# Kernel optimization log

Hardware: AMD Instinct MI355X
Metric: run time of the kernel (lower is better)

## Reference

```python
import math
import jax, jax.numpy as jnp
from jax import lax

D_MODEL = 1024
BATCH = 4
SEQ = 4096
DEPTH = 2
DEC_BATCH = 128
DEC_SEQ = 1
PAST_LEN = 2048
PAGE_SIZE = 128

HEAD_DIM = 64
N_NSA_HEADS = (D_MODEL // 2) // HEAD_DIM
N_NSA_KV = N_NSA_HEADS // 4
NSA_GROUP = N_NSA_HEADS // N_NSA_KV
N_GDN_HEADS = (D_MODEL // 2) // HEAD_DIM
NSA_WIDTH = N_NSA_HEADS * HEAD_DIM
GDN_WIDTH = N_GDN_HEADS * HEAD_DIM
MIX_WIDTH = NSA_WIDTH + GDN_WIDTH
KV_WIDTH = N_NSA_KV * HEAD_DIM
GDN_QKV = 3 * GDN_WIDTH
CMP_BLOCK = 32
SLC_BLOCK = 64
TOP_N = 16
N_LOCAL = 2
WINDOW = 512
Q_BLOCK = 128
GDN_CHUNK = 64
GDN_CONV = 4
FFN_CONV = 3
D_FF = ((8 * D_MODEL // 3 + 127) // 128) * 128
PLE_DIM = 256
LN_EPS = 1e-5
RMS_EPS = 1e-6
DN_ALPHA = (2 * DEPTH) ** 0.25
DN_BETA = (8 * DEPTH) ** -0.25
NEG = -1e30

C_Q = 0
C_KV = C_Q + NSA_WIDTH
C_WIN = C_KV + 4 * KV_WIDTH
C_GATE = C_WIN + 2 * KV_WIDTH
C_GQKV = C_GATE + 3 * N_NSA_HEADS
C_GA = C_GQKV + GDN_QKV
C_GB = C_GA + N_GDN_HEADS
C_GZ = C_GB + N_GDN_HEADS
IN_WIDTH = C_GZ + GDN_WIDTH
V_COLS = ((C_KV + KV_WIDTH, C_KV + 2 * KV_WIDTH), (C_KV + 3 * KV_WIDTH, C_WIN),
          (C_WIN + KV_WIDTH, C_GATE), (C_GQKV + 2 * GDN_WIDTH, C_GA))


def alibi_slopes():
    return 2.0 ** (-8.0 * jnp.arange(1, N_NSA_HEADS + 1, dtype=jnp.float32) / N_NSA_HEADS)


def layer_norm(x, g, b):
    xf = x.astype(jnp.float32)
    mu = xf.mean(-1, keepdims=True)
    var = jnp.square(xf - mu).mean(-1, keepdims=True)
    return ((xf - mu) * lax.rsqrt(var + LN_EPS) * g.astype(jnp.float32) + b.astype(jnp.float32)).astype(x.dtype)


def causal_dwconv(x, buf, w):
    xp = jnp.concatenate([buf.astype(x.dtype), x], axis=1)
    y = lax.conv_general_dilated(xp, w[:, None, :].astype(x.dtype), window_strides=(1,), padding='VALID',
                                 dimension_numbers=('NWC', 'WIO', 'NWC'), feature_group_count=x.shape[-1])
    return y, xp[:, -(w.shape[0] - 1):]


def compress_blocks(rows, pe, phi):
    B, Lp, Hk, D = rows.shape
    blk = rows.reshape(B, Lp // CMP_BLOCK, CMP_BLOCK, Hk, D) + pe[None, None, :, None, :]
    return jnp.einsum('bnhd,de->bnhe', blk.mean(axis=2), phi)


def nsa_block(q, q_pos, kc, vc, ks_blk, vs_blk):
    B, Tq, H, D = q.shape
    Nc, Ns = kc.shape[1], ks_blk.shape[2]
    qg = q.reshape(B, Tq, N_NSA_KV, NSA_GROUP, D)
    sl = alibi_slopes().reshape(N_NSA_KV, NSA_GROUP)
    scale = D ** -0.5
    qpf = q_pos.astype(jnp.float32)
    c_end = jnp.arange(Nc) * CMP_BLOCK + (CMP_BLOCK - 1)
    c_mid = jnp.arange(Nc, dtype=jnp.float32) * CMP_BLOCK + (CMP_BLOCK - 1) / 2
    c_mask = c_end[None, :] <= q_pos[:, None]
    s = jnp.einsum('btngd,bcnd->bngtc', qg, kc).astype(jnp.float32) * scale
    s = s - sl[None, :, :, None, None] * (qpf[:, None] - c_mid[None, :])[None, None, None]
    p = jax.nn.softmax(jnp.where(c_mask, s, NEG), axis=-1) * c_mask
    o_cmp = jnp.einsum('bngtc,bcnd->btngd', p.astype(vc.dtype), vc)
    imp = p.sum(axis=2).reshape(B, N_NSA_KV, Tq, Ns, SLC_BLOCK // CMP_BLOCK).sum(-1)
    blk = jnp.arange(Ns)
    cur = q_pos // SLC_BLOCK
    future = blk[None, :] > cur[:, None]
    forced = (blk[None, :] == 0) | (((cur[:, None] - blk[None, :]) < N_LOCAL) & ~future)
    score = jnp.where(future, -jnp.inf, jnp.where(forced, jnp.inf, imp))
    k_eff = min(TOP_N, Ns)
    _, idx = lax.top_k(score, k_eff)
    b_i = jnp.arange(B)[:, None, None, None]
    h_i = jnp.arange(N_NSA_KV)[None, :, None, None]
    kg = ks_blk[b_i, h_i, idx]
    vg = vs_blk[b_i, h_i, idx]
    tok = idx[..., None] * SLC_BLOCK + jnp.arange(SLC_BLOCK)
    dist = q_pos[None, None, :, None, None] - tok
    valid = dist >= 0
    s2 = jnp.einsum('btngd,bntksd->bngtks', qg, kg).astype(jnp.float32) * scale
    s2 = s2 - sl[None, :, :, None, None, None] * dist.astype(jnp.float32)[:, :, None]
    s2 = jnp.where(valid[:, :, None], s2, NEG).reshape(B, N_NSA_KV, NSA_GROUP, Tq, k_eff * SLC_BLOCK)
    p2 = jax.nn.softmax(s2, axis=-1).reshape(B, N_NSA_KV, NSA_GROUP, Tq, k_eff, SLC_BLOCK)
    o_slc = jnp.einsum('bngtks,bntksd->btngd', p2.astype(vg.dtype), vg)
    return o_cmp.reshape(B, Tq, H, D), o_slc.reshape(B, Tq, H, D)


def window_attend(q, q_pos, k, v, k_pos):
    B, NB, Tb, H, D = q.shape
    qg = q.reshape(B, NB, Tb, N_NSA_KV, NSA_GROUP, D)
    sl = alibi_slopes().reshape(N_NSA_KV, NSA_GROUP)
    s = jnp.einsum('bjtngd,bjsnd->bjngts', qg, k).astype(jnp.float32) * (D ** -0.5)
    dist = q_pos[:, :, None] - k_pos[:, None, :]
    mask = (dist >= 0) & (dist < WINDOW) & (k_pos[:, None, :] >= 0)
    s = s - sl[None, None, :, :, None, None] * dist.astype(jnp.float32)[None, :, None, None]
    p = jax.nn.softmax(jnp.where(mask[None, :, None, None], s, NEG), axis=-1)
    o = jnp.einsum('bjngts,bjsnd->bjtngd', p.astype(v.dtype), v)
    return o.reshape(B, NB, Tb, H, D)


def gated_delta_chunked(q, k, v, g, beta, S0):
    B, T, H, D = q.shape
    C = GDN_CHUNK
    Tp = -(-T // C) * C

    def prep(a):
        a = jnp.pad(a, [(0, 0), (0, Tp - T)] + [(0, 0)] * (a.ndim - 2))
        a = a.reshape((B, Tp // C, C) + a.shape[2:])
        return jnp.moveaxis(jnp.moveaxis(a, 3, 2), 1, 0)

    q, k, v, g, beta = prep(q), prep(k), prep(v), prep(g), prep(beta)
    gc = jnp.cumsum(g, axis=-1)
    ar = jnp.arange(C)
    diff = gc[..., :, None] - gc[..., None, :]
    dec_strict = jnp.exp(jnp.where(ar[:, None] > ar[None, :], diff, -jnp.inf))
    dec_incl = jnp.exp(jnp.where(ar[:, None] >= ar[None, :], diff, -jnp.inf))
    kb = k * beta[..., None]
    A = jnp.einsum('nbhid,nbhjd->nbhij', kb, k) * dec_strict + jnp.eye(C, dtype=jnp.float32)
    rhs = jnp.concatenate([v * beta[..., None], kb * jnp.exp(gc)[..., None]], axis=-1)
    X = lax.linalg.triangular_solve(A, rhs, left_side=True, lower=True)
    val, kcd = X[..., :D], X[..., D:]
    inner = jnp.einsum('nbhid,nbhjd->nbhij', q, k) * dec_incl
    qg = q * jnp.exp(gc)[..., None]
    glast = gc[..., -1]
    kend = k * jnp.exp(glast[..., None] - gc)[..., None]

    def step(S, xs):
        val_c, kcd_c, inner_c, qg_c, kend_c, gl = xs
        vn = val_c - jnp.einsum('bhcd,bhde->bhce', kcd_c, S)
        o = jnp.einsum('bhcd,bhde->bhce', qg_c, S) + jnp.einsum('bhij,bhje->bhie', inner_c, vn)
        S = S * jnp.exp(gl)[..., None, None] + jnp.einsum('bhcd,bhce->bhde', kend_c, vn)
        return S, o

    S, o = lax.scan(step, S0, (val, kcd, inner, qg, kend, glast))
    o = jnp.moveaxis(jnp.moveaxis(o, 0, 1), 2, 3).reshape(B, Tp, H, D)[:, :T]
    return o, S


def l2norm(x):
    return x * lax.rsqrt(jnp.sum(x * x, axis=-1, keepdims=True) + RMS_EPS)


def trunk_layer(x, p, kv_past, win_buf, gdn_state, gdn_buf, ffn_buf,
                w_in, nsa_pe, nsa_phi, gdn_conv_w, gdn_A_log, gdn_dt_bias, gdn_norm_w, w_out,
                ln_g, ln_b, ffn_w_up, ffn_conv_w, ffn_w_down, ple_w_proj, ple_w_gate):
    B, T, _ = x.shape
    H, Hk, D = N_NSA_HEADS, N_NSA_KV, HEAD_DIM
    f32 = jnp.float32
    past = 0 if kv_past is None else kv_past.shape[1]
    q_pos = past + jnp.arange(T, dtype=jnp.int32)
    h = x @ w_in
    q = h[..., C_Q:C_KV].reshape(B, T, H, D)
    kv_new = h[..., C_KV:C_WIN].reshape(B, T, 4, Hk, D)
    win_new = h[..., C_WIN:C_GATE].reshape(B, T, 2, Hk, D)
    gates = jax.nn.sigmoid(h[..., C_GATE:C_GQKV]).reshape(B, T, H, 3)
    kv_all = kv_new if kv_past is None else jnp.concatenate([kv_past.astype(kv_new.dtype), kv_new], axis=1)
    L = kv_all.shape[1]
    Lp = -(-L // SLC_BLOCK) * SLC_BLOCK
    kv_all = jnp.pad(kv_all, ((0, 0), (0, Lp - L), (0, 0), (0, 0), (0, 0)))
    kc = compress_blocks(kv_all[:, :, 0], nsa_pe[0], nsa_phi[0])
    vc = compress_blocks(kv_all[:, :, 1], nsa_pe[1], nsa_phi[1])
    sel = kv_all[:, :, 2:4].reshape(B, Lp // SLC_BLOCK, SLC_BLOCK, 2, Hk, D).transpose(3, 0, 4, 1, 2, 5)
    ks_blk, vs_blk = sel[0], sel[1]
    if T > Q_BLOCK and T % Q_BLOCK == 0:
        nb = T // Q_BLOCK
        o_cmp, o_slc = lax.map(lambda a: nsa_block(a[0], a[1], kc, vc, ks_blk, vs_blk),
                               (q.reshape(B, nb, Q_BLOCK, H, D).swapaxes(0, 1), q_pos.reshape(nb, Q_BLOCK)))
        o_cmp = o_cmp.swapaxes(0, 1).reshape(B, T, H, D)
        o_slc = o_slc.swapaxes(0, 1).reshape(B, T, H, D)
    else:
        o_cmp, o_slc = nsa_block(q, q_pos, kc, vc, ks_blk, vs_blk)
    if win_buf is None:
        nb = T // Q_BLOCK
        nw = WINDOW // Q_BLOCK + 1
        wp = jnp.pad(win_new, ((0, 0), (WINDOW, 0), (0, 0), (0, 0), (0, 0))).reshape(B, nb + nw - 1, Q_BLOCK, 2, Hk, D)
        wk = jnp.stack([wp[:, i:i + nb] for i in range(nw)], axis=2).reshape(B, nb, nw * Q_BLOCK, 2, Hk, D)
        k_pos = jnp.arange(nb)[:, None] * Q_BLOCK - WINDOW + jnp.arange(nw * Q_BLOCK)[None, :]
        o_win = window_attend(q.reshape(B, nb, Q_BLOCK, H, D), q_pos.reshape(nb, Q_BLOCK),
                              wk[:, :, :, 0], wk[:, :, :, 1], k_pos)
        new_win = win_new[:, -min(WINDOW, T):]
    else:
        wb = win_buf.shape[1]
        wk = jnp.concatenate([win_buf.astype(win_new.dtype), win_new], axis=1)
        k_pos = past - wb + jnp.arange(wb + T)
        o_win = window_attend(q[:, None], q_pos[None], wk[:, None, :, 0], wk[:, None, :, 1], k_pos[None])
# ... rest of the reference not shown
```

## Files before the change

### kernel.hip

```cpp
#define PROBE_DBL 0
#include <hip/hip_runtime.h>
#include <cstdio>
#include <cstdint>
namespace pg8 {
#define PG8_LAS __attribute__((address_space(3)))
typedef unsigned short bf16_t;
typedef short bf16x8 __attribute__((ext_vector_type(8)));
typedef float f32x4 __attribute__((ext_vector_type(4)));
typedef unsigned u32x4 __attribute__((ext_vector_type(4)));
constexpr int BM = 256, BK = 64, HALF = 128, HTB = HALF * BK * 2  , STAGE_BYTES = 8 * HTB, NXCD = 8, WGM = 8;

__host__ __device__ __forceinline__ int lds_byte(int r, int c) { const int st = (r >> 4) * 2 + (c >> 5), rr = r & 15, cc = c & 31, ob = rr * 64 + cc * 2; return st * 1024 + (ob ^ (((ob >> 9) & 1) << 5)); }
__host__ __device__ __forceinline__ void stage_rc(int b, int& R, int& C) { const int st = b / 1024, sb = b % 1024, swz = sb ^ (((sb >> 9) & 1) << 5); R = (st >> 1) * 16 + swz / 64; C = (st & 1) * 32 + (swz % 64) / 2; }
__host__ __device__ __forceinline__ int perm32(int rho) { const int n = rho >> 4, i = rho & 15; return 8 * (i >> 2) + 4 * n + (i & 3); }

struct Unit { int pm, pn; };
struct Gemm { const bf16_t* A; const bf16_t* Bt; int M, N, K; };

struct StaticOrder {
    int nM, nN, nwg, G, c;
    __host__ __device__ void init(int M, int N, int G_, int c_) { nM = M / BM; nN = N / BM; nwg = nM * nN; G = G_; c = c_; }
    __host__ __device__ bool next(int i, Unit& u) const {
        const long L = (long)i * G + c; if (L >= nwg) return false;
        int wgid = (int)L; { const int q = nwg / NXCD, r = nwg % NXCD, xcd = wgid % NXCD, off = wgid / NXCD; wgid = (xcd < r ? xcd * (q + 1) : r * (q + 1) + (xcd - r) * q) + off; }
// ... 210 lines not shown
constexpr size_t WS_GV = WS_GK + alup((size_t)MTOT * 512 * 4);
constexpr size_t WS_GG = WS_GV + alup((size_t)MTOT * 512 * 4);
constexpr size_t WS_GB = WS_GG + alup((size_t)MTOT * 8 * 4);
constexpr size_t WS_KCP = WS_GB + alup((size_t)MTOT * 8 * 4);
constexpr size_t WS_VCP = WS_KCP + alup((size_t)4 * 128 * 128 * 4);
constexpr size_t WS_KCS = WS_VCP + alup((size_t)4 * 128 * 128 * 4);
constexpr size_t WS_VCS = WS_KCS + alup((size_t)DB * 64 * 128 * 4);
constexpr size_t WS_KCB = WS_VCS + alup((size_t)DB * 64 * 128 * 4);
constexpr size_t WS_VCB = WS_KCB + alup((size_t)4 * 128 * 128 * 2);
constexpr size_t WS_SC = WS_VCB + alup((size_t)4 * 128 * 128 * 2);
constexpr size_t WS_OG = WS_SC + alup((size_t)MTOT * 8 * 4 * 4);
constexpr size_t WS_SMASK = WS_OG + alup((size_t)MPR * 512 * 4);
constexpr size_t WS_OCMP = WS_SMASK + alup((size_t)DB * 2 * 8);
constexpr size_t WS_PART = WS_OCMP + alup((size_t)DB * 2 * 256 * 4);
constexpr size_t WS_END = WS_PART + alup((size_t)DB * 2 * 25 * 264 * 4);
constexpr int CW_Q0 = 64, CW_Q1 = 128, CW_U0 = 192, CW_U1 = 256, CW_P0 = 320, CW_P1 = 384;
constexpr int CW_BAR = 4096;

constexpr int CTLB = 1024, RING_BYTES = 131072, MISC_OFF = 0, ARGS_OFF = 256, LDS_BYTES = 147456;

__device__ __forceinline__ float bf2f(bf16 v) { return __uint_as_float(((unsigned)v) << 16); }
__device__ __forceinline__ unsigned f2bf(float f) { unsigned u = __float_as_uint(f); return (u + 0x7fffu + ((u >> 16) & 1u)) >> 16; }
__device__ __forceinline__ unsigned pk2(float lo, float hi) { return f2bf(lo) | (f2bf(hi) << 16); }
__device__ __forceinline__ float wave_sum(float v) {
#pragma unroll
    for (int o = 1; o < 64; o <<= 1) v += __shfl_xor(v, o);
    return v;
}
__device__ __forceinline__ float wave_max(float v) {
#pragma unroll
    for (int o = 1; o < 64; o <<= 1) v = fmaxf(v, __shfl_xor(v, o));
    return v;
}
__device__ __forceinline__ void wave_lds_sync() { asm volatile("s_waitcnt lgkmcnt(0)" ::: "memory"); }
__device__ __forceinline__ float sigmoidf_(float x) { return 1.0f / (1.0f + __expf(-x)); }
__device__ __forceinline__ float siluf_(float x) { return x / (1.0f + __expf(-x)); }
__device__ __forceinline__ float softplusf_(float x) { return fmaxf(x, 0.f) + log1pf(__expf(-fabsf(x))); }

#define XB_TMO      128
#define XB_XCNT(j)  (256  + 64 * (j))
#define XB_XSUB(j)  (1280 + 64 * (j))
#define XB_XGEN(j)  (2304 + 64 * (j))
#define XB_TOP      3328
#define XB_TOPGEN   3392
#define XCD_BAR_WORDS 3456
#define XB_SPIN_CAP (1u << 18)
__device__ __forceinline__ unsigned xb_ld(unsigned* p)              { return __hip_atomic_load(p, __ATOMIC_RELAXED, __HIP_MEMORY_SCOPE_AGENT); }
__device__ __forceinline__ unsigned xb_add(unsigned* p, unsigned v) { return __hip_atomic_fetch_add(p, v, __ATOMIC_RELAXED, __HIP_MEMORY_SCOPE_AGENT); }
__device__ __forceinline__ unsigned xb_xcc_id() { return (unsigned)__builtin_amdgcn_s_getreg((3 << 11) | 20) & 0xFu; }
#define XB_SPIN(cond, bar) do { unsigned _sp = 0; while (cond) { __builtin_amdgcn_s_sleep(1); \
    if ((++_sp & 255u) == 0u) { if (xb_ld(&(bar)[XB_TMO])) break; if (_sp > XB_SPIN_CAP) { atomicAdd(&(bar)[XB_TMO], 1u); break; } } } } while (0)
__device__ __forceinline__ int xb_lane() { int ln; asm volatile("v_mbcnt_lo_u32_b32 %0, -1, 0\n\tv_mbcnt_hi_u32_b32 %0, -1, %0" : "=v"(ln)); return ln; }
struct XcdBarrier { unsigned* bar; unsigned x; volatile LAS unsigned* st; bool w0;   };
__device__ __forceinline__ XcdBarrier xcd_barrier_post(unsigned* bar, volatile LAS unsigned* st) {
    XcdBarrier b; b.bar = bar; b.x = xb_xcc_id(); b.st = st;
    if (threadIdx.x == 0) (void)xb_add(&bar[XB_XCNT(b.x)], 1u);
    return b;
}
__device__ __forceinline__ void xcd_barrier_complete(unsigned* bar, unsigned x, unsigned& nloc, unsigned& nx) {
    const unsigned G = gridDim.x * gridDim.y * gridDim.z;
    unsigned sum, cnt, mine, sp = 0u;
    for (;;) {
        sum = 0u; cnt = 0u; mine = 0u;
#pragma unroll
        for (unsigned j = 0; j < 16; ++j) { const unsigned c = xb_ld(&bar[XB_XCNT(j)]); sum += c; cnt += (c > 0u) ? 1u : 0u; mine = (j == x) ? c : mine; }
        if (sum == G) break;
// ... 291 lines not shown
    const float* SC = (const float*)(AWS + WS_SC);
    const bf16* H = (const bf16*)(AWS + WS_H); bf16* MIX = (bf16*)(AWS + WS_MIX);
    const float nw = ((const float*)AIN(I_GNW))[l * 64 + lane];
    LAS float* kb = wl; LAS float* qb = wl + 64;
    size_t o = (size_t)row0 * 512 + hh * 64 + lane;
    float nk = GK[o], nq = GQ[o], nv = GV[o], ng = SC[((size_t)row0 * 8 + hh) * 4], nb = SC[((size_t)row0 * 8 + hh) * 4 + 1], nz = bf2f(H[(size_t)row0 * HW + HGZ + hh * 64 + lane]);
    for (int s = 0; s < nsteps; ++s) {
        const int m = row0 + s;
        const float kv = nk, qv = nq, vv = nv, gv = ng, bv = nb, zv = nz;
        if (s + 1 < nsteps) { const size_t o2 = (size_t)(m + 1) * 512 + hh * 64 + lane;
            nk = GK[o2]; nq = GQ[o2]; nv = GV[o2]; ng = SC[((size_t)(m + 1) * 8 + hh) * 4]; nb = SC[((size_t)(m + 1) * 8 + hh) * 4 + 1]; nz = bf2f(H[(size_t)(m + 1) * HW + HGZ + hh * 64 + lane]); }
        wave_lds_sync(); kb[lane] = kv; qb[lane] = qv; wave_lds_sync();
        const float al = gv;
        float u0 = 0.f, u1 = 0.f, u2 = 0.f, u3 = 0.f;
#pragma unroll
        for (int d = 0; d < 64; d += 4) { const f32x4 k4 = *(const LAS f32x4*)(kb + d); u0 += k4[0] * S[d]; u1 += k4[1] * S[d + 1]; u2 += k4[2] * S[d + 2]; u3 += k4[3] * S[d + 3]; }
        const float u = (u0 + u1) + (u2 + u3);
        const float w = bv * (vv - al * u);
        float o0 = 0.f, o1 = 0.f, o2 = 0.f, o3 = 0.f;
#pragma unroll
        for (int d = 0; d < 64; d += 4) { const f32x4 k4 = *(const LAS f32x4*)(kb + d); const f32x4 q4 = *(const LAS f32x4*)(qb + d);
            S[d] = al * S[d] + k4[0] * w; S[d + 1] = al * S[d + 1] + k4[1] * w; S[d + 2] = al * S[d + 2] + k4[2] * w; S[d + 3] = al * S[d + 3] + k4[3] * w;
            o0 += q4[0] * S[d]; o1 += q4[1] * S[d + 1]; o2 += q4[2] * S[d + 2]; o3 += q4[3] * S[d + 3]; }
        const float ov = (o0 + o1) + (o2 + o3);
        const float ms = wave_sum(ov * ov) * (1.f / 64.f);
        MIX[(size_t)m * DM + 512 + hh * 64 + lane] = (bf16)f2bf(ov * rsqrtf(ms + RMS_EPS) * nw * siluf_(zv));
    }
}

__device__ __forceinline__ float quad_sum(float v) {
    const float t = v + __int_as_float(__builtin_amdgcn_mov_dpp(__float_as_int(v), 0xB1, 0xF, 0xF, true));
    return t + __int_as_float(__builtin_amdgcn_mov_dpp(__float_as_int(t), 0x4E, 0xF, 0xF, true));
}
constexpr int GC_NS = 16, GC_KQ = 0, GC_SC = GC_NS * 128, GC_V = GC_SC + GC_NS * 4, GC_BUF = GC_V + GC_NS * 16;
typedef float f32x2 __attribute__((ext_vector_type(2)));
__device__ __forceinline__ void gdn_chain4(const Ctx& c, int l, int b, int hh, int wq, LAS float* st, int lane) {
    const float* GQ = (const float*)(AWS + WS_GQ); const float* GK = (const float*)(AWS + WS_GK); const float* GV = (const float*)(AWS + WS_GV); const float* SC = (const float*)(AWS + WS_SC);
    float* OG = (float*)(AWS + WS_OG);
    const int j = lane & 3, ec = lane >> 2, e = wq * 16 + ec;
    const size_t row0 = (size_t)b * SEQ;
    f32x2 S2[8];
#pragma unroll
    for (int i = 0; i < 8; ++i) S2[i] = (f32x2){0.f, 0.f};
    f32x4 kq[8], scv, vv;
    const int w31 = lane & 31;
    const float* kqsrc = ((w31 < 16) ? GK : GQ) + hh * 64 + 4 * (w31 & 15);
    float* ogp = OG + (row0 + j) * 512 + hh * 64 + e;
#define GC_GLOAD(s0_) do { _Pragma("unroll") for (int x = 0; x < 8; ++x) kq[x] = *(const f32x4*)(kqsrc + (row0 + (s0_) + 2 * x + (lane >> 5)) * 512); \
        scv = *(const f32x4*)(SC + ((row0 + (s0_) + (lane & 15)) * 8 + hh) * 4); vv = *(const f32x4*)(GV + (row0 + (s0_) + (lane >> 2)) * 512 + hh * 64 + wq * 16 + 4 * (lane & 3)); } while (0)
#define GC_LSTORE(buf_) do { LAS float* bb_ = st + (buf_) * GC_BUF; _Pragma("unroll") for (int x = 0; x < 8; ++x) *(LAS f32x4*)(bb_ + GC_KQ + (2 * x + (lane >> 5)) * 128 + 4 * w31) = kq[x]; \
        if (lane < 16) *(LAS f32x4*)(bb_ + GC_SC + lane * 4) = scv; *(LAS f32x4*)(bb_ + GC_V + (lane >> 2) * 16 + 4 * (lane & 3)) = vv; } while (0)
    GC_GLOAD(0); GC_LSTORE(0);
    for (int s0 = 0; s0 < SEQ; s0 += GC_NS) {
        const int buf = (s0 >> 4) & 1; const bool more = s0 + GC_NS < SEQ;
        if (more) GC_GLOAD(s0 + GC_NS);
        wave_lds_sync();
        const LAS float* bb = st + buf * GC_BUF;
        float osel = 0.f;
        f32x4 kA[4], qA[4], kB[4], qB[4], scA, scB; float vA, vB;
#define GC_RD(K_, Q_, SC_, V_, sp_) do { const LAS float* kr_ = bb + GC_KQ + (sp_) * 128 + 16 * j; _Pragma("unroll") for (int i = 0; i < 4; ++i) { K_[i] = *(const LAS f32x4*)(kr_ + 4 * i); Q_[i] = *(const LAS f32x4*)(kr_ + 64 + 4 * i); } \
            SC_ = *(const LAS f32x4*)(bb + GC_SC + (sp_) * 4); V_ = bb[GC_V + (sp_) * 16 + ec]; } while (0)
#define GC_STEP(K_, Q_, SC_, V_, sp_) do { \
            f32x2 k2[8], q2[8]; _Pragma("unroll") for (int i = 0; i < 4; ++i) { k2[2 * i] = (f32x2){K_[i][0], K_[i][1]}; k2[2 * i + 1] = (f32x2){K_[i][2], K_[i][3]}; q2[2 * i] = (f32x2){Q_[i][0], Q_[i][1]}; q2[2 * i + 1] = (f32x2){Q_[i][2], Q_[i][3]}; } \
            const float al = SC_[0]; const f32x2 al2 = (f32x2){al, al}; \
            f32x2 ua = k2[0] * S2[0], ub = k2[1] * S2[1], uc = k2[2] * S2[2], ud = k2[3] * S2[3]; \
            ua = k2[4] * S2[4] + ua; ub = k2[5] * S2[5] + ub; uc = k2[6] * S2[6] + uc; ud = k2[7] * S2[7] + ud; \
            f32x2 ra = q2[0] * S2[0], rb = q2[1] * S2[1], rc = q2[2] * S2[2], rd = q2[3] * S2[3]; \
            ra = q2[4] * S2[4] + ra; rb = q2[5] * S2[5] + rb; rc = q2[6] * S2[6] + rc; rd = q2[7] * S2[7] + rd; \
            f32x2 aS[8]; _Pragma("unroll") for (int i = 0; i < 8; ++i) aS[i] = al2 * S2[i]; \
            const f32x2 us = (ua + ub) + (uc + ud); const float u = quad_sum(us[0] + us[1]); \
            const float w = SC_[1] * (V_ - al * u); const f32x2 w2 = (f32x2){w, w}; \
            _Pragma("unroll") for (int i = 0; i < 8; ++i) S2[i] = k2[i] * w2 + aS[i]; \
            const f32x2 rs = (ra + rb) + (rc + rd); const float r = quad_sum(rs[0] + rs[1]); \
            const float o = fmaf(al, r, SC_[2] * w); \
            osel = (((sp_) & 3) == j) ? o : osel; \
            if (((sp_) & 3) == 3) ogp[(size_t)(s0 + ((sp_) & ~3)) * 512] = osel; asm volatile("" :: "v"(SC_[3]));   } while (0)
        GC_RD(kA, qA, scA, vA, 0);
#pragma unroll
        for (int sp = 0; sp < GC_NS; sp += 2) {
            GC_RD(kB, qB, scB, vB, sp + 1); __builtin_amdgcn_sched_barrier(0);
            GC_STEP(kA, qA, scA, vA, sp); __builtin_amdgcn_sched_barrier(0);
            if (sp + 2 < GC_NS) { GC_RD(kA, qA, scA, vA, sp + 2); } __builtin_amdgcn_sched_barrier(0);
            GC_STEP(kB, qB, scB, vB, sp + 1); __builtin_amdgcn_sched_barrier(0);
        }
#undef GC_RD
#undef GC_STEP
        if (more) GC_LSTORE(buf ^ 1);
    }
#undef GC_GLOAD
#undef GC_LSTORE
    float* o = AOUT + O_GSP + (((size_t)l * 4 + b) * 8 + hh) * 4096;
#pragma unroll
    for (int i = 0; i < 8; ++i) { o[(16 * j + 2 * i) * 64 + e] = S2[i][0]; o[(16 * j + 2 * i + 1) * 64 + e] = S2[i][1]; }
}
__device__ __forceinline__ void sample_combine(const Ctx& c, int l, int bn, int lane);
__device__ __forceinline__ void p4b_gdn_norm(const Ctx& c0, int l) {
    const Ctx c = relaunder(c0);
    const int gw = c.bid * 8 + c.wave, NGW = c.G * 8, lane = c.lane;
    const float* OG = (const float*)(AWS + WS_OG); const bf16* H = (const bf16*)(AWS + WS_H); bf16* MIX = (bf16*)(AWS + WS_MIX);
    const float nw = ((const float*)AIN(I_GNW))[l * 64 + lane];
    for (int bn = gw; bn < DB * 2; bn += NGW) sample_combine(c, l, bn, lane);
    for (int it = gw; it < MPR * 8; it += NGW) { const int hh = it & 7, m = it >> 3;
        const float ov = OG[(size_t)m * 512 + hh * 64 + lane]; const float zv = bf2f(H[(size_t)m * HW + HGZ + hh * 64 + lane]);
        const float ms = wave_sum(ov * ov) * (1.f / 64.f);
        MIX[(size_t)m * DM + 512 + hh * 64 + lane] = (bf16)f2bf(ov * rsqrtf(ms + RMS_EPS) * nw * siluf_(zv)); }
}
__device__ __forceinline__ void gdn_item_prompt(const Ctx& c, int l, int b, int hh, LAS float* wl, int lane) {
    float S[64];
#pragma unroll
    for (int d = 0; d < 64; ++d) S[d] = 0.f;
    gdn_steps(c, l, b * SEQ, SEQ, hh, S, wl, lane);
    float* o = AOUT + O_GSP + (((size_t)l * 4 + b) * 8 + hh) * 4096;
#pragma unroll
    for (int d = 0; d < 64; ++d) o[d * 64 + lane] = S[d];
}
__device__ __forceinline__ void gdn_item_sample(const Ctx& c, int l, int b, int hh, LAS float* wl, int lane) {
    const float* s0 = (const float*)AIN(I_SGDN) + (((size_t)l * DB + b) * 8 + hh) * 4096;
    float S[64];
#pragma unroll
    for (int d = 0; d < 64; ++d) S[d] = s0[d * 64 + lane];
    gdn_steps(c, l, MPR + b, 1, hh, S, wl, lane);
    float* o = AOUT + O_GSS + (((size_t)l * DB + b) * 8 + hh) * 4096;
#pragma unroll
    for (int d = 0; d < 64; ++d) o[d * 64 + lane] = S[d];
}

typedef short bf16x8v __attribute__((ext_vector_type(8)));
typedef float f32x16 __attribute__((ext_vector_type(16)));
typedef short s16x4v __attribute__((ext_vector_type(4)));
typedef float f32x2v_ __attribute__((ext_vector_type(2))); typedef __bf16 bf16x2v_ __attribute__((ext_vector_type(2)));
__device__ __forceinline__ unsigned cvtpk(float lo, float hi) { f32x2v_ v = {lo, hi}; bf16x2v_ b = __builtin_convertvector(v, bf16x2v_); return __builtin_bit_cast(unsigned, b); }
__device__ __forceinline__ int crow(int r, int hi) { return (r & 3) + 8 * (r >> 2) + 4 * hi; }
constexpr int NL_KS = 0, NL_VS = 16384, NL_IMP = 32768, NL_IMPB = 4 * 64 * 65 * 4, NL_MASK = NL_IMP + NL_IMPB, NL_WSF = NL_MASK + 512, NL_END = NL_WSF + 8 * 256;
static_assert(NL_END <= RING_BYTES && CTLB + RING_BYTES <= LDS_BYTES, "nsa unit LDS");
constexpr float LOG2E = 1.4426950408889634f, C2S = 0.125f * 1.4426950408889634f, MCLAMP = -1.0e4f, SNEG = -1.0e30f;
struct NsaSm { float m, l; f32x16 o0, o1; };
__device__ __forceinline__ float rowmax32(const f32x16& p0, const f32x16& p1) {
// ... 406 lines not shown
    float* pt = (float*)(AWS + WS_PART) + (size_t)it * 264;
    if (lane == 0) { *(f32x4*)pt = (f32x4){st.m[0], st.m[1], st.m[2], st.m[3]}; *(f32x4*)(pt + 4) = (f32x4){st.l[0], st.l[1], st.l[2], st.l[3]}; }
#pragma unroll
    for (int g = 0; g < 4; ++g) pt[8 + g * 64 + lane] = st.o[g];
}
__device__ __forceinline__ void sample_combine(const Ctx& c, int l, int bn, int lane) {
    const int n = bn & 1, b = bn >> 1, row = MPR + b;
    const float* pt = (const float*)(AWS + WS_PART) + (size_t)bn * 25 * 264; const float* HS = (const float*)(AWS + WS_HS); const float* oc = (const float*)(AWS + WS_OCMP) + (size_t)bn * 256;
    float res[2][4];
#pragma unroll
    for (int br = 0; br < 2; ++br) { const int p0 = br ? 16 : 0, np = br ? 9 : 16;
        float M[4] = {NEGV, NEGV, NEGV, NEGV};
#pragma unroll 4
        for (int k = 0; k < np; ++k) { const f32x4 mv = *(const f32x4*)(pt + (size_t)(p0 + k) * 264);
#pragma unroll
            for (int g = 0; g < 4; ++g) M[g] = fmaxf(M[g], mv[g]); }
        float L[4] = {0.f, 0.f, 0.f, 0.f}, O[4] = {0.f, 0.f, 0.f, 0.f};
#pragma unroll 4
        for (int k = 0; k < np; ++k) { const float* pp = pt + (size_t)(p0 + k) * 264; const f32x4 mv = *(const f32x4*)pp, lv = *(const f32x4*)(pp + 4);
#pragma unroll
            for (int g = 0; g < 4; ++g) { const float f = __expf(mv[g] - M[g]); L[g] += lv[g] * f; O[g] += pp[8 + g * 64 + lane] * f; } }
#pragma unroll
        for (int g = 0; g < 4; ++g) res[br][g] = L[g] > 0.f ? O[g] / L[g] : 0.f; }
    bf16* MIX = (bf16*)(AWS + WS_MIX);
#pragma unroll
    for (int g = 0; g < 4; ++g) { const int hq = n * 4 + g; const float* gp = HS + (size_t)row * 64 + hq * 3;
        MIX[(size_t)row * DM + hq * 64 + lane] = (bf16)f2bf(sigmoidf_(gp[0]) * oc[g * 64 + lane] + sigmoidf_(gp[1]) * res[0][g] + sigmoidf_(gp[2]) * res[1][g]); }
}
__device__ __forceinline__ void p4_mixers(const Ctx& c0, int l, int rep = 0) {
    const Ctx c = relaunder(c0);
    LAS float* wl = (LAS float*)(c.lds + c.wave * 4096);
    const int lane = c.lane;
    if (!(rep && (AIN_DBL & 32))) {
        if (c.bid < 64 && c.wave < 2) { const int ci = c.bid * 2 + c.wave; gdn_chain4(c, l, ci >> 5, (ci >> 2) & 7, ci & 3, (LAS float*)(c.lds + 32768 + c.wave * 20480), lane); }
        else if (c.bid >= 64 || (c.wave & 2) != 0) {
            unsigned* head = c.ctl + (l ? CW_Q1 : CW_Q0) + rep * 1024;
            constexpr int N_GS = DB * 8, N_NS = DB * 2 * 25, N_ALL = N_GS + N_NS;
            for (;;) {
                unsigned it = 0;
                if (lane == 0) it = __hip_atomic_fetch_add(head, 1u, __ATOMIC_RELAXED, __HIP_MEMORY_SCOPE_AGENT);
                it = (unsigned)__builtin_amdgcn_readfirstlane((int)it);
                if (it >= (unsigned)N_ALL) break;
                if (it < (unsigned)N_NS) sample_part(c, l, (int)it, wl, lane);
                else { const int k = (int)it - N_NS; gdn_item_sample(c, l, k >> 3, k & 7, wl, lane); }
            }
        }
        __syncthreads();
    }
    {
        volatile LAS unsigned* slot = (volatile LAS unsigned*)(c.lds - CTLB + MISC_OFF + 64);
        for (;;) {
            if (c.wave == 0 && hw_lane() == 0) { unsigned* head = c.ctl + (l ? CW_U1 : CW_U0) + rep * 1024; *slot = __hip_atomic_fetch_add(head, 1u, __ATOMIC_RELAXED, __HIP_MEMORY_SCOPE_AGENT); }
            __syncthreads();
            const unsigned u = *slot;
            __syncthreads();
            if (u >= 512u) break;
            nsa_unit(c, l, (int)(u >> 1) & 3, (int)u & 1, 63 - (int)(u >> 3));
        }
    }
}

__device__ __forceinline__ void p_ln(const Ctx& c0, int l, int which, bool final_out) {
    const Ctx c = relaunder(c0);
    const int gw = c.bid * 8 + c.wave, NGW = c.G * 8, lane = c.lane;
    const float* T1 = (const float*)(AWS + WS_T1); float* XF = (float*)(AWS + WS_XF); bf16* XB = (bf16*)(AWS + WS_XB);
    const float* g = (const float*)AIN(I_LNG) + (size_t)(l * 3 + which) * DM; const float* bb = (const float*)AIN(I_LNB) + (size_t)(l * 3 + which) * DM;
    f32x4 gv[4], bv[4];
#pragma unroll
    for (int j = 0; j < 4; ++j) { gv[j] = *(const f32x4*)(g + lane * 4 + 256 * j); bv[j] = *(const f32x4*)(bb + lane * 4 + 256 * j); }
    for (int m = gw; m < MTOT; m += NGW) {
        const float* xr = T1 + (size_t)m * DM + lane * 4; f32x4 v[4]; float s = 0.f;
#pragma unroll
        for (int j = 0; j < 4; ++j) { v[j] = *(const f32x4*)(xr + 256 * j); s += (v[j][0] + v[j][1]) + (v[j][2] + v[j][3]); }
        const float mean = wave_sum(s) * (1.f / DM); float s2 = 0.f;
#pragma unroll
        for (int j = 0; j < 4; ++j) { v[j] = v[j] - mean; s2 += (v[j][0] * v[j][0] + v[j][1] * v[j][1]) + (v[j][2] * v[j][2] + v[j][3] * v[j][3]); }
        const float rstd = rsqrtf(wave_sum(s2) * (1.f / DM) + LN_EPS);
        float* of = final_out ? (m < MPR ? AOUT + O_YP + (size_t)m * DM : AOUT + O_YS + (size_t)(m - MPR) * DM) : XF + (size_t)m * DM;
#pragma unroll
        for (int j = 0; j < 4; ++j) { const f32x4 y = v[j] * rstd * gv[j] + bv[j]; *(f32x4*)(of + lane * 4 + 256 * j) = y;
            if (!final_out) { u32x2 w; w.x = pk2(y[0], y[1]); w.y = pk2(y[2], y[3]); *(u32x2*)(XB + (size_t)m * DM + lane * 4 + 256 * j) = w; } }
    }
}

__device__ __forceinline__ float gelu_erf(float x) { return 0.5f * x * (1.0f + erff(x * 0.70710678118654752f)); }
__device__ __forceinline__ void p8_act(const Ctx& c0, int l) {
    const Ctx c = relaunder(c0);
    const bf16* UP = (const bf16*)(AWS + WS_UP); bf16* ACT = (bf16*)(AWS + WS_ACT);
    const float* fw = (const float*)AIN(I_FCW) + (size_t)l * 3 * DFF; const float* sfc = (const float*)AIN(I_SFCONV) + (size_t)l * DB * 2 * DFF;
    const size_t gt = (size_t)c.bid * 512 + c.tid, GT = (size_t)c.G * 512;
    constexpr int CPR = DFF / 4;
    for (size_t i = gt; i < (size_t)MTOT * CPR; i += GT) { const int m = (int)(i / CPR), cc = (int)(i % CPR) * 4;
        const u32x2 u0 = *(const u32x2*)(UP + (size_t)m * UPW + cc); const u32x2 um = *(const u32x2*)(UP + (size_t)m * UPW + DFF + cc);
        float x0[4] = {__uint_as_float(u0.x << 16), __uint_as_float(u0.x & 0xffff0000u), __uint_as_float(u0.y << 16), __uint_as_float(u0.y & 0xffff0000u)};
        float mu[4] = {__uint_as_float(um.x << 16), __uint_as_float(um.x & 0xffff0000u), __uint_as_float(um.y << 16), __uint_as_float(um.y & 0xffff0000u)};
        float x1[4] = {0.f, 0.f, 0.f, 0.f}, x2[4] = {0.f, 0.f, 0.f, 0.f};
        if (m < MPR) { const int t = m & (SEQ - 1);
            if (t >= 1) { const u32x2 w = *(const u32x2*)(UP + (size_t)(m - 1) * UPW + cc); x1[0] = __uint_as_float(w.x << 16); x1[1] = __uint_as_float(w.x & 0xffff0000u); x1[2] = __uint_as_float(w.y << 16); x1[3] = __uint_as_float(w.y & 0xffff0000u); }
            if (t >= 2) { const u32x2 w = *(const u32x2*)(UP + (size_t)(m - 2) * UPW + cc); x2[0] = __uint_as_float(w.x << 16); x2[1] = __uint_as_float(w.x & 0xffff0000u); x2[2] = __uint_as_float(w.y << 16); x2[3] = __uint_as_float(w.y & 0xffff0000u); } }
        else { const int b = m - MPR; const f32x4 s0 = *(const f32x4*)(sfc + ((size_t)b * 2 + 0) * DFF + cc), s1 = *(const f32x4*)(sfc + ((size_t)b * 2 + 1) * DFF + cc);
#pragma unroll
            for (int j = 0; j < 4; ++j) { x2[j] = s0[j]; x1[j] = s1[j]; } }
        const f32x4 w0 = *(const f32x4*)(fw + cc), w1 = *(const f32x4*)(fw + DFF + cc), w2 = *(const f32x4*)(fw + 2 * DFF + cc);
        float r[4];
#pragma unroll
        for (int j = 0; j < 4; ++j) r[j] = gelu_erf(w0[j] * x2[j] + w1[j] * x1[j] + w2[j] * x0[j]) * mu[j];
        u32x2 w; w.x = pk2(r[0], r[1]); w.y = pk2(r[2], r[3]); *(u32x2*)(ACT + (size_t)m * DFF + cc) = w; }
    { float* o = AOUT + O_FCP + (size_t)l * 4 * 2 * DFF;
      for (size_t i = gt; i < (size_t)4 * 2 * DFF; i += GT) { const int cc = (int)(i % DFF), r = (int)(i / DFF) & 1, b = (int)(i / (2 * DFF)); o[i] = bf2f(UP[(size_t)(b * SEQ + SEQ - 2 + r) * UPW + cc]); } }
    { float* o = AOUT + O_FCS + (size_t)l * DB * 2 * DFF;
      for (size_t i = gt; i < (size_t)DB * 2 * DFF; i += GT) { const int cc = (int)(i % DFF), r = (int)(i / DFF) & 1, b = (int)(i / (2 * DFF)); o[i] = (r == 0) ? sfc[i + DFF] : bf2f(UP[(size_t)(MPR + b) * UPW + cc]); } }
}

constexpr int NPH = 2 + 2 * 12;
__global__ void __launch_bounds__(512, 2) fwd_kernel(Args a) {
    extern __shared__ __attribute__((aligned(16))) unsigned char lds_raw[];
    Ctx c; c.lds = (LAS unsigned char*)lds_raw + CTLB; LAS unsigned char* lctl = (LAS unsigned char*)lds_raw; c.tid = threadIdx.x; c.lane = c.tid & 63; c.wave = __builtin_amdgcn_readfirstlane(c.tid >> 6); c.bid = blockIdx.x; c.G = gridDim.x;
    volatile LAS unsigned* MISC = (volatile LAS unsigned*)(lctl + MISC_OFF);
    if (c.tid < CTLB / 4) ((LAS unsigned*)lctl)[c.tid] = 0u;
    __syncthreads();
    { const unsigned* ap = (const unsigned*)&a; LAS unsigned* la = (LAS unsigned*)(lctl + ARGS_OFF); if (c.tid < 58) la[c.tid] = ap[c.tid]; c.la = la; }
    __syncthreads();
    c.ctl = (unsigned*)(AWS + WS_CTL);
    XcdBarrier bar; bar.bar = c.ctl + CW_BAR; bar.x = 0; bar.st = nullptr; bar.w0 = (c.wave == 0);
    const int lo = a.ph_lo, hi = a.ph_hi, dbl = a.dbl;
    if (hi - lo > 1 || dbl) { bar = xcd_barrier_post(c.ctl + CW_BAR, MISC + 8); bar.w0 = (c.wave == 0); }
#define GEMM_CALL(...) do { for (int rp = 0; rp <= ((dbl >> 4) & 1); ++rp) { if (rp) xcd_barrier(bar); __VA_ARGS__; } } while (0)
#define IN(k) (lo <= (k) && (k) < hi)
#define SEAM(k) do { if (IN(k) && IN((k) + 1)) xcd_barrier(bar); } while (0)
    const Ctx cb = c;
    LAS unsigned char* ring = cb.lds;
    if (IN(0)) { p0_prologue(cb); } SEAM(0);
    if (IN(1)) {
        const Ctx c = relaunder(cb);
        for (int l = 0; l < 2; ++l) {
            pg8::Gemm g{(const pg8::bf16_t*)(AWS + WS_PB) + (size_t)l * MPAD * PLED, (const pg8::bf16_t*)(AWS + WS_WPJ) + (size_t)l * DM * PLED, MPAD, DM, PLED};
            pg8::StaticOrder S; S.init(MPAD, DM, c.G, c.bid); pg8::EpiF32 E{(float*)(AWS + WS_PP) + (size_t)l * MPAD * DM, DM};
            pg8::gemm_phase<pg8::EpiF32, pg8::StaticOrder, false, false>(ring, g, S, E, c.wave); }
    } SEAM(1);
// ... 63 lines not shown
```

Measured before the change: 3.977 ms.

## Split GDN chain across 8 lanes per column, rework FFN conv activation, prefetch LN rows

The prompt GatedDeltaNet recurrence now uses 8 lanes per state column (gdn_chain8) across 4 waves per block, so each lane holds half as much state and the critical path per token is shorter. The FFN conv+GELU activation is restructured so each wave sweeps 16 rows down a column group, reusing the previous two rows from registers. It also swaps erf-based GELU for an Abramowitz-Stegun polynomial approximation. LayerNorm prefetches the next row and uses a DPP/readlane wave reduction, also applied in the GDN norm. The polynomial GELU slightly changes numerics, and more waves are now dedicated to the serial chain instead of the work queue.

```diff
diff --git a/kernel.hip b/kernel.hip
--- a/kernel.hip
+++ b/kernel.hip
@@ -266,6 +266,14 @@
     for (int o = 1; o < 64; o <<= 1) v = fmaxf(v, __shfl_xor(v, o));
     return v;
 }
+__device__ __forceinline__ float wave_sum_fast(float v) {
+    float t = v + __int_as_float(__builtin_amdgcn_mov_dpp(__float_as_int(v), 0xB1, 0xF, 0xF, true));
+    t = t + __int_as_float(__builtin_amdgcn_mov_dpp(__float_as_int(t), 0x4E, 0xF, 0xF, true));
+    t = t + __int_as_float(__builtin_amdgcn_mov_dpp(__float_as_int(t), 0x141, 0xF, 0xF, true));
+    t = t + __int_as_float(__builtin_amdgcn_mov_dpp(__float_as_int(t), 0x140, 0xF, 0xF, true));
+    const int ti = __float_as_int(t);
+    return (__int_as_float(__builtin_amdgcn_readlane(ti, 0)) + __int_as_float(__builtin_amdgcn_readlane(ti, 16))) + (__int_as_float(__builtin_amdgcn_readlane(ti, 32)) + __int_as_float(__builtin_amdgcn_readlane(ti, 48)));
+}
 __device__ __forceinline__ void wave_lds_sync() { asm volatile("s_waitcnt lgkmcnt(0)" ::: "memory"); }
 __device__ __forceinline__ float sigmoidf_(float x) { return 1.0f / (1.0f + __expf(-x)); }
 __device__ __forceinline__ float siluf_(float x) { return x / (1.0f + __expf(-x)); }
@@ -623,24 +631,28 @@
     const float t = v + __int_as_float(__builtin_amdgcn_mov_dpp(__float_as_int(v), 0xB1, 0xF, 0xF, true));
     return t + __int_as_float(__builtin_amdgcn_mov_dpp(__float_as_int(t), 0x4E, 0xF, 0xF, true));
 }
-constexpr int GC_NS = 16, GC_KQ = 0, GC_SC = GC_NS * 128, GC_V = GC_SC + GC_NS * 4, GC_BUF = GC_V + GC_NS * 16;
+constexpr int GC_NS = 16, GC_KQ = 0, GC_SC = GC_NS * 128, GC_V = GC_SC + GC_NS * 4, GC_BUF = GC_V + GC_NS * 8;
 typedef float f32x2 __attribute__((ext_vector_type(2)));
-__device__ __forceinline__ void gdn_chain4(const Ctx& c, int l, int b, int hh, int wq, LAS float* st, int lane) {
+__device__ __forceinline__ float oct_sum_dpp(float v) {
+    const float t = quad_sum(v);
+    return t + __int_as_float(__builtin_amdgcn_mov_dpp(__float_as_int(t), 0x141, 0xF, 0xF, true));
+}
+__device__ __forceinline__ void gdn_chain8(const Ctx& c, int l, int b, int hh, int wq, LAS float* st, int lane) {
     const float* GQ = (const float*)(AWS + WS_GQ); const float* GK = (const float*)(AWS + WS_GK); const float* GV = (const float*)(AWS + WS_GV); const float* SC = (const float*)(AWS + WS_SC);
     float* OG = (float*)(AWS + WS_OG);
-    const int j = lane & 3, ec = lane >> 2, e = wq * 16 + ec;
+    const int j = lane & 7, ec = lane >> 3, e = wq * 8 + ec;
     const size_t row0 = (size_t)b * SEQ;
-    f32x2 S2[8];
-#pragma unroll
-    for (int i = 0; i < 8; ++i) S2[i] = (f32x2){0.f, 0.f};
+    f32x2 S2[4];
+#pragma unroll
+    for (int i = 0; i < 4; ++i) S2[i] = (f32x2){0.f, 0.f};
     f32x4 kq[8], scv, vv;
     const int w31 = lane & 31;
     const float* kqsrc = ((w31 < 16) ? GK : GQ) + hh * 64 + 4 * (w31 & 15);
     float* ogp = OG + (row0 + j) * 512 + hh * 64 + e;
 #define GC_GLOAD(s0_) do { _Pragma("unroll") for (int x = 0; x < 8; ++x) kq[x] = *(const f32x4*)(kqsrc + (row0 + (s0_) + 2 * x + (lane >> 5)) * 512); \
-        scv = *(const f32x4*)(SC + ((row0 + (s0_) + (lane & 15)) * 8 + hh) * 4); vv = *(const f32x4*)(GV + (row0 + (s0_) + (lane >> 2)) * 512 + hh * 64 + wq * 16 + 4 * (lane & 3)); } while (0)
+        scv = *(const f32x4*)(SC + ((row0 + (s0_) + (lane & 15)) * 8 + hh) * 4); vv = *(const f32x4*)(GV + (row0 + (s0_) + (w31 >> 1)) * 512 + hh * 64 + wq * 8 + 4 * (lane & 1)); } while (0)
 #define GC_LSTORE(buf_) do { LAS float* bb_ = st + (buf_) * GC_BUF; _Pragma("unroll") for (int x = 0; x < 8; ++x) *(LAS f32x4*)(bb_ + GC_KQ + (2 * x + (lane >> 5)) * 128 + 4 * w31) = kq[x]; \
-        if (lane < 16) *(LAS f32x4*)(bb_ + GC_SC + lane * 4) = scv; *(LAS f32x4*)(bb_ + GC_V + (lane >> 2) * 16 + 4 * (lane & 3)) = vv; } while (0)
+        if (lane < 16) *(LAS f32x4*)(bb_ + GC_SC + lane * 4) = scv; if (lane < 32) *(LAS f32x4*)(bb_ + GC_V + (lane >> 1) * 8 + 4 * (lane & 1)) = vv; } while (0)
     GC_GLOAD(0); GC_LSTORE(0);
     for (int s0 = 0; s0 < SEQ; s0 += GC_NS) {
         const int buf = (s0 >> 4) & 1; const bool more = s0 + GC_NS < SEQ;
@@ -648,24 +660,22 @@
         wave_lds_sync();
         const LAS float* bb = st + buf * GC_BUF;
         float osel = 0.f;
-        f32x4 kA[4], qA[4], kB[4], qB[4], scA, scB; float vA, vB;
-#define GC_RD(K_, Q_, SC_, V_, sp_) do { const LAS float* kr_ = bb + GC_KQ + (sp_) * 128 + 16 * j; _Pragma("unroll") for (int i = 0; i < 4; ++i) { K_[i] = *(const LAS f32x4*)(kr_ + 4 * i); Q_[i] = *(const LAS f32x4*)(kr_ + 64 + 4 * i); } \
-            SC_ = *(const LAS f32x4*)(bb + GC_SC + (sp_) * 4); V_ = bb[GC_V + (sp_) * 16 + ec]; } while (0)
+        f32x4 kA[2], qA[2], kB[2], qB[2], scA, scB; float vA, vB;
+#define GC_RD(K_, Q_, SC_, V_, sp_) do { const LAS float* kr_ = bb + GC_KQ + (sp_) * 128 + 8 * j; _Pragma("unroll") for (int i = 0; i < 2; ++i) { K_[i] = *(const LAS f32x4*)(kr_ + 4 * i); Q_[i] = *(const LAS f32x4*)(kr_ + 64 + 4 * i); } \
+            SC_ = *(const LAS f32x4*)(bb + GC_SC + (sp_) * 4); V_ = bb[GC_V + (sp_) * 8 + ec]; } while (0)
 #define GC_STEP(K_, Q_, SC_, V_, sp_) do { \
-            f32x2 k2[8], q2[8]; _Pragma("unroll") for (int i = 0; i < 4; ++i) { k2[2 * i] = (f32x2){K_[i][0], K_[i][1]}; k2[2 * i + 1] = (f32x2){K_[i][2], K_[i][3]}; q2[2 * i] = (f32x2){Q_[i][0], Q_[i][1]}; q2[2 * i + 1] = (f32x2){Q_[i][2], Q_[i][3]}; } \
+            f32x2 k2[4], q2[4]; _Pragma("unroll") for (int i = 0; i < 2; ++i) { k2[2 * i] = (f32x2){K_[i][0], K_[i][1]}; k2[2 * i + 1] = (f32x2){K_[i][2], K_[i][3]}; q2[2 * i] = (f32x2){Q_[i][0], Q_[i][1]}; q2[2 * i + 1] = (f32x2){Q_[i][2], Q_[i][3]}; } \
             const float al = SC_[0]; const f32x2 al2 = (f32x2){al, al}; \
-            f32x2 ua = k2[0] * S2[0], ub = k2[1] * S2[1], uc = k2[2] * S2[2], ud = k2[3] * S2[3]; \
-            ua = k2[4] * S2[4] + ua; ub = k2[5] * S2[5] + ub; uc = k2[6] * S2[6] + uc; ud = k2[7] * S2[7] + ud; \
-            f32x2 ra = q2[0] * S2[0], rb = q2[1] * S2[1], rc = q2[2] * S2[2], rd = q2[3] * S2[3]; \
-            ra = q2[4] * S2[4] + ra; rb = q2[5] * S2[5] + rb; rc = q2[6] * S2[6] + rc; rd = q2[7] * S2[7] + rd; \
-            f32x2 aS[8]; _Pragma("unroll") for (int i = 0; i < 8; ++i) aS[i] = al2 * S2[i]; \
-            const f32x2 us = (ua + ub) + (uc + ud); const float u = quad_sum(us[0] + us[1]); \
+            f32x2 ua = k2[0] * S2[0], ub = k2[1] * S2[1]; ua = k2[2] * S2[2] + ua; ub = k2[3] * S2[3] + ub; \
+            f32x2 ra = q2[0] * S2[0], rb = q2[1] * S2[1]; ra = q2[2] * S2[2] + ra; rb = q2[3] * S2[3] + rb; \
+            f32x2 aS[4]; _Pragma("unroll") for (int i = 0; i < 4; ++i) aS[i] = al2 * S2[i]; \
+            const f32x2 us = ua + ub; const float u = oct_sum_dpp(us[0] + us[1]); \
             const float w = SC_[1] * (V_ - al * u); const f32x2 w2 = (f32x2){w, w}; \
-            _Pragma("unroll") for (int i = 0; i < 8; ++i) S2[i] = k2[i] * w2 + aS[i]; \
-            const f32x2 rs = (ra + rb) + (rc + rd); const float r = quad_sum(rs[0] + rs[1]); \
+            _Pragma("unroll") for (int i = 0; i < 4; ++i) S2[i] = k2[i] * w2 + aS[i]; \
+            const f32x2 rs = ra + rb; const float r = oct_sum_dpp(rs[0] + rs[1]); \
             const float o = fmaf(al, r, SC_[2] * w); \
-            osel = (((sp_) & 3) == j) ? o : osel; \
-            if (((sp_) & 3) == 3) ogp[(size_t)(s0 + ((sp_) & ~3)) * 512] = osel; asm volatile("" :: "v"(SC_[3]));   } while (0)
+            osel = (((sp_) & 7) == j) ? o : osel; \
+            if (((sp_) & 7) == 7) ogp[(size_t)(s0 + ((sp_) & ~7)) * 512] = osel; asm volatile("" :: "v"(SC_[3]));   } while (0)
         GC_RD(kA, qA, scA, vA, 0);
 #pragma unroll
         for (int sp = 0; sp < GC_NS; sp += 2) {
@@ -682,7 +692,7 @@
 #undef GC_LSTORE
     float* o = AOUT + O_GSP + (((size_t)l * 4 + b) * 8 + hh) * 4096;
 #pragma unroll
-    for (int i = 0; i < 8; ++i) { o[(16 * j + 2 * i) * 64 + e] = S2[i][0]; o[(16 * j + 2 * i + 1) * 64 + e] = S2[i][1]; }
+    for (int i = 0; i < 4; ++i) { o[(8 * j + 2 * i) * 64 + e] = S2[i][0]; o[(8 * j + 2 * i + 1) * 64 + e] = S2[i][1]; }
 }
 __device__ __forceinline__ void sample_combine(const Ctx& c, int l, int bn, int lane);
 __device__ __forceinline__ void p4b_gdn_norm(const Ctx& c0, int l) {
@@ -693,7 +703,7 @@
     for (int bn = gw; bn < DB * 2; bn += NGW) sample_combine(c, l, bn, lane);
     for (int it = gw; it < MPR * 8; it += NGW) { const int hh = it & 7, m = it >> 3;
         const float ov = OG[(size_t)m * 512 + hh * 64 + lane]; const float zv = bf2f(H[(size_t)m * HW + HGZ + hh * 64 + lane]);
-        const float ms = wave_sum(ov * ov) * (1.f / 64.f);
+        const float ms = wave_sum_fast(ov * ov) * (1.f / 64.f);
         MIX[(size_t)m * DM + 512 + hh * 64 + lane] = (bf16)f2bf(ov * rsqrtf(ms + RMS_EPS) * nw * siluf_(zv)); }
 }
 __device__ __forceinline__ void gdn_item_prompt(const Ctx& c, int l, int b, int hh, LAS float* wl, int lane) {
@@ -1166,8 +1176,8 @@
     LAS float* wl = (LAS float*)(c.lds + c.wave * 4096);
     const int lane = c.lane;
     if (!(rep && (AIN_DBL & 32))) {
-        if (c.bid < 64 && c.wave < 2) { const int ci = c.bid * 2 + c.wave; gdn_chain4(c, l, ci >> 5, (ci >> 2) & 7, ci & 3, (LAS float*)(c.lds + 32768 + c.wave * 20480), lane); }
-        else if (c.bid >= 64 || (c.wave & 2) != 0) {
+        if (c.bid < 64 && c.wave < 4) { const int ci = c.bid * 4 + c.wave; gdn_chain8(c, l, ci >> 6, (ci >> 3) & 7, ci & 7, (LAS float*)(c.lds + 32768 + c.wave * 20480), lane); }
+        else if (c.bid >= 64) {
             unsigned* head = c.ctl + (l ? CW_Q1 : CW_Q0) + rep * 1024;
             constexpr int N_GS = DB * 8, N_NS = DB * 2 * 25, N_ALL = N_GS + N_NS;
             for (;;) {
@@ -1202,14 +1212,21 @@
     f32x4 gv[4], bv[4];
 #pragma unroll
     for (int j = 0; j < 4; ++j) { gv[j] = *(const f32x4*)(g + lane * 4 + 256 * j); bv[j] = *(const f32x4*)(bb + lane * 4 + 256 * j); }
+    f32x4 nx[4];
+    if (gw < MTOT) {
+#pragma unroll
+        for (int j = 0; j < 4; ++j) nx[j] = *(const f32x4*)(T1 + (size_t)gw * DM + lane * 4 + 256 * j); }
     for (int m = gw; m < MTOT; m += NGW) {
-        const float* xr = T1 + (size_t)m * DM + lane * 4; f32x4 v[4]; float s = 0.f;
-#pragma unroll
-        for (int j = 0; j < 4; ++j) { v[j] = *(const f32x4*)(xr + 256 * j); s += (v[j][0] + v[j][1]) + (v[j][2] + v[j][3]); }
-        const float mean = wave_sum(s) * (1.f / DM); float s2 = 0.f;
+        f32x4 v[4]; float s = 0.f;
+#pragma unroll
+        for (int j = 0; j < 4; ++j) { v[j] = nx[j]; s += (v[j][0] + v[j][1]) + (v[j][2] + v[j][3]); }
+        if (m + NGW < MTOT) {
+#pragma unroll
+            for (int j = 0; j < 4; ++j) nx[j] = *(const f32x4*)(T1 + (size_t)(m + NGW) * DM + lane * 4 + 256 * j); }
+        const float mean = wave_sum_fast(s) * (1.f / DM); float s2 = 0.f;
 #pragma unroll
         for (int j = 0; j < 4; ++j) { v[j] = v[j] - mean; s2 += (v[j][0] * v[j][0] + v[j][1] * v[j][1]) + (v[j][2] * v[j][2] + v[j][3] * v[j][3]); }
-        const float rstd = rsqrtf(wave_sum(s2) * (1.f / DM) + LN_EPS);
+        const float rstd = rsqrtf(wave_sum_fast(s2) * (1.f / DM) + LN_EPS);
         float* of = final_out ? (m < MPR ? AOUT + O_YP + (size_t)m * DM : AOUT + O_YS + (size_t)(m - MPR) * DM) : XF + (size_t)m * DM;
 #pragma unroll
         for (int j = 0; j < 4; ++j) { const f32x4 y = v[j] * rstd * gv[j] + bv[j]; *(f32x4*)(of + lane * 4 + 256 * j) = y;
@@ -1217,28 +1234,59 @@
     }
 }
 
+__device__ __forceinline__ float gelu_as(float v) {
+    const float av = fabsf(v), t = __builtin_amdgcn_rcpf(av * 0.2316418882f + 1.0f);
+    float q = t * 0.5307027145f + (-0.7265760135f); q = q * t + 0.7107068705f; q = q * t + (-0.142248368f); q = q * t + 0.127414796f; q = q * t;
+    const float e = __builtin_amdgcn_exp2f((v * v) * (-0.72134752044f));
+    const float m = v * (q * e);
+    return v < 0.f ? m : v - m;
+}
 __device__ __forceinline__ float gelu_erf(float x) { return 0.5f * x * (1.0f + erff(x * 0.70710678118654752f)); }
 __device__ __forceinline__ void p8_act(const Ctx& c0, int l) {
     const Ctx c = relaunder(c0);
+    const int lane = c.lane, gw = c.bid * 8 + c.wave, NGW = c.G * 8;
     const bf16* UP = (const bf16*)(AWS + WS_UP); bf16* ACT = (bf16*)(AWS + WS_ACT);
     const float* fw = (const float*)AIN(I_FCW) + (size_t)l * 3 * DFF; const float* sfc = (const float*)AIN(I_SFCONV) + (size_t)l * DB * 2 * DFF;
+    constexpr int NCG = DFF / 8, NCW = (NCG + 63) / 64, NRB = MPR / 16;
+    for (int it = gw; it < NRB * NCW; it += NGW) {
+        const int rb = it / NCW, cgi = (it % NCW) * 64 + lane; const bool on = cgi < NCG; const int cc = (on ? cgi : 0) * 8;
+        const int m0 = rb * 16; const bool first = (m0 & (SEQ - 1)) == 0;
+        float w0[8], w1[8], w2[8];
+#pragma unroll
+        for (int h = 0; h < 2; ++h) { const f32x4 a = *(const f32x4*)(fw + cc + 4 * h), b = *(const f32x4*)(fw + DFF + cc + 4 * h), d = *(const f32x4*)(fw + 2 * DFF + cc + 4 * h);
+#pragma unroll
+            for (int q = 0; q < 4; ++q) { w0[4 * h + q] = a[q]; w1[4 * h + q] = b[q]; w2[4 * h + q] = d[q]; } }
+        float x2[8], x1[8];
+        { u32x4 h2 = (u32x4){0u, 0u, 0u, 0u}, h1 = (u32x4){0u, 0u, 0u, 0u};
+          if (!first) { h2 = *(const u32x4*)(UP + (size_t)(m0 - 2) * UPW + cc); h1 = *(const u32x4*)(UP + (size_t)(m0 - 1) * UPW + cc); }
+          unpack8(h2, x2); unpack8(h1, x1); }
+#pragma unroll 1
+        for (int r8 = 0; r8 < 2; ++r8) {
+            u32x4 ur[8], mr[8];
+#pragma unroll
+            for (int r = 0; r < 8; ++r) { ur[r] = *(const u32x4*)(UP + (size_t)(m0 + r8 * 8 + r) * UPW + cc); mr[r] = *(const u32x4*)(UP + (size_t)(m0 + r8 * 8 + r) * UPW + DFF + cc); }
+#pragma unroll
+            for (int r = 0; r < 8; ++r) { float x0[8], mu[8]; unpack8(ur[r], x0); unpack8(mr[r], mu);
+                float y[8];
+#pragma unroll
+                for (int q = 0; q < 8; ++q) y[q] = gelu_as(w0[q] * x2[q] + w1[q] * x1[q] + w2[q] * x0[q]) * mu[q];
+                u32x4 o; o.x = pk2(y[0], y[1]); o.y = pk2(y[2], y[3]); o.z = pk2(y[4], y[5]); o.w = pk2(y[6], y[7]);
+                if (on) *(u32x4*)(ACT + (size_t)(m0 + r8 * 8 + r) * DFF + cc) = o;
+#pragma unroll
+                for (int q = 0; q < 8; ++q) { x2[q] = x1[q]; x1[q] = x0[q]; } }
+        }
+    }
     const size_t gt = (size_t)c.bid * 512 + c.tid, GT = (size_t)c.G * 512;
     constexpr int CPR = DFF / 4;
-    for (size_t i = gt; i < (size_t)MTOT * CPR; i += GT) { const int m = (int)(i / CPR), cc = (int)(i % CPR) * 4;
+    for (size_t i = gt; i < (size_t)DB * CPR; i += GT) { const int b = (int)(i / CPR), cc = (int)(i % CPR) * 4, m = MPR + b;
         const u32x2 u0 = *(const u32x2*)(UP + (size_t)m * UPW + cc); const u32x2 um = *(const u32x2*)(UP + (size_t)m * UPW + DFF + cc);
-        float x0[4] = {__uint_as_float(u0.x << 16), __uint_as_float(u0.x & 0xffff0000u), __uint_as_float(u0.y << 16), __uint_as_float(u0.y & 0xffff0000u)};
-        float mu[4] = {__uint_as_float(um.x << 16), __uint_as_float(um.x & 0xffff0000u), __uint_as_float(um.y << 16), __uint_as_float(um.y & 0xffff0000u)};
-        float x1[4] = {0.f, 0.f, 0.f, 0.f}, x2[4] = {0.f, 0.f, 0.f, 0.f};
-        if (m < MPR) { const int t = m & (SEQ - 1);
-            if (t >= 1) { const u32x2 w = *(const u32x2*)(UP + (size_t)(m - 1) * UPW + cc); x1[0] = __uint_as_float(w.x << 16); x1[1] = __uint_as_float(w.x & 0xffff0000u); x1[2] = __uint_as_float(w.y << 16); x1[3] = __uint_as_float(w.y & 0xffff0000u); }
-            if (t >= 2) { const u32x2 w = *(const u32x2*)(UP + (size_t)(m - 2) * UPW + cc); x2[0] = __uint_as_float(w.x << 16); x2[1] = __uint_as_float(w.x & 0xffff0000u); x2[2] = __uint_as_float(w.y << 16); x2[3] = __uint_as_float(w.y & 0xffff0000u); } }
-        else { const int b = m - MPR; const f32x4 s0 = *(const f32x4*)(sfc + ((size_t)b * 2 + 0) * DFF + cc), s1 = *(const f32x4*)(sfc + ((size_t)b * 2 + 1) * DFF + cc);
-#pragma unroll
-            for (int j = 0; j < 4; ++j) { x2[j] = s0[j]; x1[j] = s1[j]; } }
+        const float x0[4] = {__uint_as_float(u0.x << 16), __uint_as_float(u0.x & 0xffff0000u), __uint_as_float(u0.y << 16), __uint_as_float(u0.y & 0xffff0000u)};
+        const float mu[4] = {__uint_as_float(um.x << 16), __uint_as_float(um.x & 0xffff0000u), __uint_as_float(um.y << 16), __uint_as_float(um.y & 0xffff0000u)};
+        const f32x4 s0 = *(const f32x4*)(sfc + ((size_t)b * 2 + 0) * DFF + cc), s1 = *(const f32x4*)(sfc + ((size_t)b * 2 + 1) * DFF + cc);
         const f32x4 w0 = *(const f32x4*)(fw + cc), w1 = *(const f32x4*)(fw + DFF + cc), w2 = *(const f32x4*)(fw + 2 * DFF + cc);
         float r[4];
 #pragma unroll
-        for (int j = 0; j < 4; ++j) r[j] = gelu_erf(w0[j] * x2[j] + w1[j] * x1[j] + w2[j] * x0[j]) * mu[j];
+        for (int j = 0; j < 4; ++j) r[j] = gelu_as(w0[j] * s0[j] + w1[j] * s1[j] + w2[j] * x0[j]) * mu[j];
         u32x2 w; w.x = pk2(r[0], r[1]); w.y = pk2(r[2], r[3]); *(u32x2*)(ACT + (size_t)m * DFF + cc) = w; }
     { float* o = AOUT + O_FCP + (size_t)l * 4 * 2 * DFF;
       for (size_t i = gt; i < (size_t)4 * 2 * DFF; i += GT) { const int cc = (int)(i % DFF), r = (int)(i / DFF) & 1, b = (int)(i / (2 * DFF)); o[i] = bf2f(UP[(size_t)(b * SEQ + SEQ - 2 + r) * UPW + cc]); } }
```

Result: faster. 3.473 ms (-12.7%).
